# Kernel tuning notes

Measured on AMD Instinct MI355X. Metric: run time of the kernel, lower is better.

The kernel has to match this reference:

```python
"""One hybrid decoder layer with parallel head groups (Hymba-style integration).

Inputs:
  x : (BATCH, SEQ, D_MODEL) residual stream
  c : (BATCH, D_MODEL) per-sequence conditioning vector (speaker / style / task)
Output:
  (BATCH, SEQ, D_MODEL) updated residual stream

Layer = macaron half-step SwiGLU FFN -> parallel hybrid token mixer
        (stick-breaking attention heads || Conformer convolution channel groups)
        -> macaron half-step SwiGLU FFN.
Every sub-layer: sandwich RMSNorm (pre and post) with adaLN shift/scale/gate from c.
"""
import jax, jax.numpy as jnp
from jax import lax

D_MODEL = 1024
BATCH = 4
SEQ = 8192
DEPTH = 1

ATTN_WIDTH = D_MODEL // 2
HEAD_DIM = 64
N_HEADS = ATTN_WIDTH // HEAD_DIM
CONV_WIDTH_CH = D_MODEL - ATTN_WIDTH
CONV_KERNEL = 31
D_FF = 2816
Q_BLOCK = 128
N_SUBLAYERS = 3
MIX_IN = 3 * ATTN_WIDTH + 2 * CONV_WIDTH_CH
RMS_EPS = 1e-6
LN_EPS = 1e-5


def rms_norm(x, g, eps=RMS_EPS):
    xf = x.astype(jnp.float32)
    y = xf * lax.rsqrt(jnp.mean(xf * xf, axis=-1, keepdims=True) + eps)
    return (y * g.astype(jnp.float32)).astype(x.dtype)


def layer_norm(x, g, b, eps=LN_EPS):
    xf = x.astype(jnp.float32)
    mu = jnp.mean(xf, axis=-1, keepdims=True)
    var = jnp.mean(jnp.square(xf - mu), axis=-1, keepdims=True)
    y = (xf - mu) * lax.rsqrt(var + eps)
    return (y * g.astype(jnp.float32) + b.astype(jnp.float32)).astype(x.dtype)


def modulate(h, shift, scale):
    return h * (1.0 + scale[:, None, :]) + shift[:, None, :]


def swiglu_ffn(h, w_in, w_out):
    gate, up = jnp.split(h @ w_in, 2, axis=-1)
    return (jax.nn.silu(gate) * up) @ w_out


def stick_breaking_attention(q, k, v):
    """q,k,v: (B,H,S,Dh). Strictly causal stick-breaking attention, no softmax, no positions.
    A[t,s] = sigmoid(z_ts) * prod_{s<j<t} (1 - sigmoid(z_tj)), z = q.k/sqrt(d), s < t.
    """
    seq = q.shape[2]
    scale = HEAD_DIM ** -0.5
    qf = q.astype(jnp.float32) * scale
    kf = k.astype(jnp.float32)
    vf = v.astype(jnp.float32)
    outs = []
    for start in range(0, seq, Q_BLOCK):
        end = start + Q_BLOCK
        q_blk = qf[:, :, start:end]
        k_ctx = kf[:, :, :end]
        v_ctx = vf[:, :, :end]
        z = jnp.einsum('bhqd,bhkd->bhqk', q_blk, k_ctx)
        q_pos = jnp.arange(start, end)[:, None]
        k_pos = jnp.arange(end)[None, :]
        strict = k_pos < q_pos
        log_one_minus = jnp.where(strict, jax.nn.log_sigmoid(-z), 0.0)
        after = lax.cumsum(log_one_minus, axis=3, reverse=True) - log_one_minus
        log_w = jax.nn.log_sigmoid(z) + after
        w = jnp.where(strict, jnp.exp(log_w), 0.0)
        outs.append(jnp.einsum('bhqk,bhkd->bhqd', w, v_ctx))
    return jnp.concatenate(outs, axis=2).astype(q.dtype)


def causal_depthwise_conv(u, w, b):
    y = lax.conv_general_dilated(
        u, w[:, None, :].astype(u.dtype), window_strides=(1,),
        padding=[(CONV_KERNEL - 1, 0)],
        dimension_numbers=('NWC', 'WIO', 'NWC'),
        feature_group_count=u.shape[-1])
    return y + b


def hybrid_mixer(h, w_in_mix, g_attn_out, conv_w, conv_b, conv_ln_g, conv_ln_b, w_out_mix):
    bsz, seq, _ = h.shape
    proj = h @ w_in_mix
    q, k, v, cv, cg = jnp.split(
        proj, [ATTN_WIDTH, 2 * ATTN_WIDTH, 3 * ATTN_WIDTH, 3 * ATTN_WIDTH + CONV_WIDTH_CH], axis=-1)

    def heads(t):
        return t.reshape(bsz, seq, N_HEADS, HEAD_DIM).transpose(0, 2, 1, 3)

    a = stick_breaking_attention(heads(q), heads(k), heads(v))
    a = rms_norm(a, g_attn_out[:, None, :])
    a = a.transpose(0, 2, 1, 3).reshape(bsz, seq, ATTN_WIDTH)

    u = cv * jax.nn.sigmoid(cg)
    u = causal_depthwise_conv(u, conv_w, conv_b)
    u = jax.nn.silu(layer_norm(u, conv_ln_g, conv_ln_b))

    return jnp.concatenate([a, u], axis=-1) @ w_out_mix


def sandwich_sublayer(x, g_pre, g_post, shift, scale, gate, res_w, fn):
    h = modulate(rms_norm(x, g_pre), shift, scale)
    y = rms_norm(fn(h), g_post)
    return x + res_w * (1.0 + gate[:, None, :]) * y


def setup_inputs(seed: int = 0) -> dict:
    key = jax.random.key(seed)
    ks = jax.random.split(key, 24)
    f32 = jnp.float32

    def nrm(k, shape, s):
        return jax.random.normal(k, shape, f32) * s

    def gain(k, n):
        return 1.0 + 0.02 * jax.random.normal(k, (n,), f32)

    return {
        "x": jax.random.normal(ks[0], (BATCH, SEQ, D_MODEL), f32),
        "c": jax.random.normal(ks[1], (BATCH, D_MODEL), f32),
        "w_ada": nrm(ks[2], (D_MODEL, 3 * N_SUBLAYERS * D_MODEL), 0.1 * D_MODEL ** -0.5),
        "b_ada": nrm(ks[3], (3 * N_SUBLAYERS * D_MODEL,), 0.02),
        "g_pre_ff1": gain(ks[4], D_MODEL),
        "g_post_ff1": gain(ks[5], D_MODEL),
        "ff1_w_in": nrm(ks[6], (D_MODEL, 2 * D_FF), D_MODEL ** -0.5),
        "ff1_w_out": nrm(ks[7], (D_FF, D_MODEL), D_FF ** -0.5),
        "g_pre_mix": gain(ks[8], D_MODEL),
        "g_post_mix": gain(ks[9], D_MODEL),
        "w_in_mix": nrm(ks[10], (D_MODEL, MIX_IN), D_MODEL ** -0.5),
        "g_attn_out": 1.0 + 0.02 * jax.random.normal(ks[11], (N_HEADS, HEAD_DIM), f32),
        "conv_w": nrm(ks[12], (CONV_KERNEL, CONV_WIDTH_CH), CONV_KERNEL ** -0.5),
        "conv_b": nrm(ks[13], (CONV_WIDTH_CH,), 0.02),
        "conv_ln_g": gain(ks[14], CONV_WIDTH_CH),
        "conv_ln_b": nrm(ks[15], (CONV_WIDTH_CH,), 0.02),
        "w_out_mix": nrm(ks[16], (D_MODEL, D_MODEL), D_MODEL ** -0.5),
        "g_pre_ff2": gain(ks[17], D_MODEL),
        "g_post_ff2": gain(ks[18], D_MODEL),
        "ff2_w_in": nrm(ks[19], (D_MODEL, 2 * D_FF), D_MODEL ** -0.5),
        "ff2_w_out": nrm(ks[20], (D_FF, D_MODEL), D_FF ** -0.5),
    }


def reference(x, c, w_ada, b_ada, g_pre_ff1, g_post_ff1, ff1_w_in, ff1_w_out,
              g_pre_mix, g_post_mix, w_in_mix, g_attn_out, conv_w, conv_b,
              conv_ln_g, conv_ln_b, w_out_mix, g_pre_ff2, g_post_ff2,
              ff2_w_in, ff2_w_out):
    mod = (jax.nn.silu(c) @ w_ada + b_ada).reshape(c.shape[0], N_SUBLAYERS, 3, D_MODEL)
    h = x
    for _layer in range(DEPTH):
        h = sandwich_sublayer(
            h, g_pre_ff1, g_post_ff1, mod[:, 0, 0], mod[:, 0, 1], mod[:, 0, 2], 0.5,
            lambda t: swiglu_ffn(t, ff1_w_in, ff1_w_out))
        h = sandwich_sublayer(
            h, g_pre_mix, g_post_mix, mod[:, 1, 0], mod[:, 1, 1], mod[:, 1, 2], 1.0,
            lambda t: hybrid_mixer(t, w_in_mix, g_attn_out, conv_w, conv_b,
                                   conv_ln_g, conv_ln_b, w_out_mix))
        h = sandwich_sublayer(
            h, g_pre_ff2, g_post_ff2, mod[:, 2, 0], mod[:, 2, 1], mod[:, 2, 2], 0.5,
            lambda t: swiglu_ffn(t, ff2_w_in, ff2_w_out))
    return h
```

## Files before the change

kernel.hip:

```cpp
#include <hip/hip_runtime.h>
#include <hip/hip_cooperative_groups.h>
#include <cstdio>
#include <cstdint>
namespace cg = cooperative_groups;
namespace pg8 {
#define PG8_LAS __attribute__((address_space(3)))
typedef unsigned short bf16_t;
typedef short bf16x8 __attribute__((ext_vector_type(8)));
typedef float f32x4 __attribute__((ext_vector_type(4)));
typedef unsigned u32x4 __attribute__((ext_vector_type(4)));
constexpr int BM = 256, BK = 64, HALF = 128, HTB = HALF * BK * 2  , STAGE_BYTES = 8 * HTB, NXCD = 8, WGM = 8;

__host__ __device__ __forceinline__ int lds_byte(int r, int c) { const int st = (r >> 4) * 2 + (c >> 5), rr = r & 15, cc = c & 31, ob = rr * 64 + cc * 2; return st * 1024 + (ob ^ (((ob >> 9) & 1) << 5)); }
__host__ __device__ __forceinline__ void stage_rc(int b, int& R, int& C) { const int st = b / 1024, sb = b % 1024, swz = sb ^ (((sb >> 9) & 1) << 5); R = (st >> 1) * 16 + swz / 64; C = (st & 1) * 32 + (swz % 64) / 2; }
__host__ __device__ __forceinline__ int perm32(int rho) { const int n = rho >> 4, i = rho & 15; return 8 * (i >> 2) + 4 * n + (i & 3); }

struct Unit { int pm, pn; };
struct Gemm { const bf16_t* A; const bf16_t* Bt; int M, N, K; };

struct StaticOrder {
    int nM, nN, nwg, G, c;
    __host__ __device__ void init(int M, int N, int G_, int c_) { nM = M / BM; nN = N / BM; nwg = nM * nN; G = G_; c = c_; }
    __host__ __device__ bool next(int i, Unit& u) const {
        const long L = (long)i * G + c; if (L >= nwg) return false;
        int wgid = (int)L; { const int q = nwg / NXCD, r = nwg % NXCD, xcd = wgid % NXCD, off = wgid / NXCD; wgid = (xcd < r ? xcd * (q + 1) : r * (q + 1) + (xcd - r) * q) + off; }
        const int nig = WGM * nN, gid = wgid / nig, fm = gid * WGM, gsz = (nM - fm) < WGM ? (nM - fm) : WGM;
        u.pm = fm + ((wgid % nig) % gsz); u.pn = (wgid % nig) / gsz; return true;
    }
    __device__ __forceinline__ void a_ready(const Unit&) const {}
    __device__ __forceinline__ void done(const Unit&) const {}
};

__device__ __forceinline__ unsigned cvt_pk_bf16(float lo, float hi) { unsigned r; asm volatile("v_cvt_pk_bf16_f32 %0, %1, %2" : "=v"(r) : "v"(lo), "v"(hi)); return r; }
typedef float f32x2 __attribute__((ext_vector_type(2)));
__device__ __forceinline__ float fast_sigmoid(float v) { return __builtin_amdgcn_rcpf(1.0f + __builtin_amdgcn_exp2f(-1.4426950408889634f * v)); }
struct EpiPlain {
    static constexpr bool PERM = true, AFTER_DRAIN = false;
    bf16_t* O; int ldc; float scale;
    __device__ __forceinline__ void operator()(const f32x4 (&acc)[2][2][4][2], const Unit& u, int wr, int wc, int fr, int fq) const {
        const int row0 = u.pm * BM + wr * 64 + fr, col0 = u.pn * BM + wc * 32 + 8 * fq;
#pragma unroll
        for (int ai = 0; ai < 2; ++ai)
#pragma unroll
            for (int m = 0; m < 4; ++m) { bf16_t* rowp = O + (size_t)(row0 + ai * HALF + m * 16) * ldc + col0;
#pragma unroll
                for (int bj = 0; bj < 2; ++bj) { const f32x4 v0 = acc[ai][bj][m][0] * scale, v1 = acc[ai][bj][m][1] * scale;
                    u32x4 w; w.x = cvt_pk_bf16(v0[0], v0[1]); w.y = cvt_pk_bf16(v0[2], v0[3]); w.z = cvt_pk_bf16(v1[0], v1[1]); w.w = cvt_pk_bf16(v1[2], v1[3]);
                    *(u32x4*)(rowp + bj * HALF) = w; } }
    }
};
struct EpiSwiGLU {
    static constexpr bool PERM = true, AFTER_DRAIN = false;
    bf16_t* O; int ldc;
    __device__ __forceinline__ void operator()(const f32x4 (&acc)[2][2][4][2], const Unit& u, int wr, int wc, int fr, int fq) const {
        const int row0 = u.pm * BM + wr * 64 + fr, col0 = u.pn * HALF + wc * 32 + 8 * fq;
#pragma unroll
        for (int ai = 0; ai < 2; ++ai)
#pragma unroll
            for (int m = 0; m < 4; ++m) { bf16_t* rowp = O + (size_t)(row0 + ai * HALF + m * 16) * ldc + col0;
                f32x4 r[2];
#pragma unroll
                for (int n = 0; n < 2; ++n) { const f32x4 g = acc[ai][0][m][n], up = acc[ai][1][m][n];
#pragma unroll
                    for (int e = 0; e < 4; ++e) r[n][e] = g[e] * fast_sigmoid(g[e]) * up[e]; }
                u32x4 w; w.x = cvt_pk_bf16(r[0][0], r[0][1]); w.y = cvt_pk_bf16(r[0][2], r[0][3]); w.z = cvt_pk_bf16(r[1][0], r[1][1]); w.w = cvt_pk_bf16(r[1][2], r[1][3]);
                *(u32x4*)rowp = w; }
    }
};
struct EpiMix {
    static constexpr bool PERM = true, AFTER_DRAIN = false;
    bf16_t *Q, *Kb, *U;
    __device__ __forceinline__ void operator()(const f32x4 (&acc)[2][2][4][2], const Unit& u, int wr, int wc, int fr, int fq) const {
        const int row0 = u.pm * BM + wr * 64 + fr;
        if (u.pn < 4) {
            bf16_t* base = (u.pn < 2) ? Q : Kb; const float sc = (u.pn < 2) ? 0.125f : 1.0f; const int col0 = (u.pn & 1) * BM + wc * 32 + 8 * fq;
#pragma unroll
            for (int ai = 0; ai < 2; ++ai)
#pragma unroll
                for (int m = 0; m < 4; ++m) { bf16_t* rowp = base + (size_t)(row0 + ai * HALF + m * 16) * 512 + col0;
#pragma unroll
                    for (int bj = 0; bj < 2; ++bj) { const f32x4 v0 = acc[ai][bj][m][0] * sc, v1 = acc[ai][bj][m][1] * sc;
                        u32x4 w; w.x = cvt_pk_bf16(v0[0], v0[1]); w.y = cvt_pk_bf16(v0[2], v0[3]); w.z = cvt_pk_bf16(v1[0], v1[1]); w.w = cvt_pk_bf16(v1[2], v1[3]);
                        *(u32x4*)(rowp + bj * HALF) = w; } }
        } else {
            const int col0 = (u.pn - 4) * HALF + wc * 32 + 8 * fq;
#pragma unroll
            for (int ai = 0; ai < 2; ++ai)
#pragma unroll
                for (int m = 0; m < 4; ++m) { bf16_t* rowp = U + (size_t)(row0 + ai * HALF + m * 16) * 512 + col0;
                    f32x4 r[2];
#pragma unroll
                    for (int n = 0; n < 2; ++n) { const f32x4 cv = acc[ai][0][m][n], cgt = acc[ai][1][m][n];
#pragma unroll
                        for (int e = 0; e < 4; ++e) r[n][e] = cv[e] * fast_sigmoid(cgt[e]); }
                    u32x4 w; w.x = cvt_pk_bf16(r[0][0], r[0][1]); w.y = cvt_pk_bf16(r[0][2], r[0][3]); w.z = cvt_pk_bf16(r[1][0], r[1][1]); w.w = cvt_pk_bf16(r[1][2], r[1][3]);
                    *(u32x4*)rowp = w; }
        }
    }
};
template <class Epi, class Sched, bool ALIGN_EPI = false, bool SP2 = false>
__device__ __forceinline__ void gemm_phase(PG8_LAS unsigned char* lds, const Gemm g, const Sched& S, const Epi& E) {
    int tid_ = threadIdx.x; asm volatile("" : "+v"(tid_));
    const int tid = tid_, wid = __builtin_amdgcn_readfirstlane(tid >> 6), lane = tid & 63, wr = wid >> 2, wc = wid & 3, fr = lane & 15, fq = lane >> 4;
    const int K = g.K, nt = K / BK;
    unsigned voffA[2], voffB[2];
#pragma unroll
    for (int i = 0; i < 2; ++i) { int R, C; stage_rc(tid * 16 + i * 8192, R, C); const int Rb = Epi::PERM ? ((R & ~31) + perm32(R & 31)) : R;
        voffA[i] = (unsigned)(R * K + C) * 2u; voffB[i] = (unsigned)(Rb * K + C) * 2u; }
    const size_t kstep = (size_t)(BK * 2);
    const size_t hstep = (size_t)HALF * K * 2;
    const size_t tstep = 2 * hstep;
    const unsigned ldsw = (unsigned)wid * 1024u;
    const int aoff = lds_byte(wr * 64 + fr, fq * 8), boff = lds_byte(wc * 32 + fr, fq * 8);
#define PG8_SA(b, h) (((b) * 2 + (h)) * HTB)
#define PG8_SB(b, h) ((4 + (b) * 2 + (h)) * HTB)
#define PG8_STAGE(bufoff, gbase, voff) do { _Pragma("unroll") for (int _i = 0; _i < 2; ++_i) \
        __builtin_amdgcn_global_load_lds((const unsigned*)((const char*)(gbase) + (voff)[_i]), (PG8_LAS unsigned*)(lds + (bufoff) + ldsw + _i * 8192), 16, 0, 0); } while (0)
#define PG8_LDA(dst, b, h) do { _Pragma("unroll") for (int m = 0; m < 4; ++m) _Pragma("unroll") for (int k = 0; k < 2; ++k) dst[m][k] = *(const PG8_LAS bf16x8*)(lds + PG8_SA(b, h) + aoff + m * 2048 + k * 1024); } while (0)
#define PG8_LDB(dst, b, h) do { _Pragma("unroll") for (int n = 0; n < 2; ++n) _Pragma("unroll") for (int k = 0; k < 2; ++k) dst[n][k] = *(const PG8_LAS bf16x8*)(lds + PG8_SB(b, h) + boff + n * 2048 + k * 1024); } while (0)
#define PG8_MMA(ai, bj, At, Bt) do { __builtin_amdgcn_s_setprio(1); _Pragma("unroll") for (int m = 0; m < 4; ++m) _Pragma("unroll") for (int n = 0; n < 2; ++n) _Pragma("unroll") for (int k = 0; k < 2; ++k) \
        acc[ai][bj][m][n] = __builtin_amdgcn_mfma_f32_16x16x32_bf16(Bt[n][k], At[m][k], acc[ai][bj][m][n], 0, 0, 0); __builtin_amdgcn_s_setprio(0); } while (0)
#define PG8_WAIT_V(n) asm volatile("s_waitcnt vmcnt(" #n ")" ::: "memory")
#define PG8_WAIT_L(n) asm volatile("s_waitcnt lgkmcnt(" #n ")" ::: "memory")
#define PG8_BAR __builtin_amdgcn_s_barrier()
#define PG8_SCHED __builtin_amdgcn_sched_barrier(0)
    Unit cur, nxt; int ui = 0;
    if (!S.next(0, cur)) return;
    f32x4 acc[2][2][4][2];
#pragma unroll
    for (int a = 0; a < 2; ++a)
#pragma unroll
        for (int b = 0; b < 2; ++b)
#pragma unroll
            for (int m = 0; m < 4; ++m)
#pragma unroll
                for (int n = 0; n < 2; ++n) acc[a][b][m][n] = (f32x4){0.f, 0.f, 0.f, 0.f};
    bf16x8 At[4][2], B0[2][2], B1[2][2];
    const char* cA = (const char*)g.A + (size_t)cur.pm * tstep; const char* cB = (const char*)g.Bt + (size_t)cur.pn * tstep;
    S.a_ready(cur);
    if constexpr (SP2) {
        PG8_STAGE(PG8_SB(0, 0), cB, voffB); PG8_STAGE(PG8_SB(0, 1), cB + hstep, voffB); PG8_STAGE(PG8_SA(0, 0), cA, voffA); PG8_STAGE(PG8_SA(0, 1), cA + hstep, voffA);
        if (wr == 1) PG8_BAR;
        PG8_WAIT_V(2); PG8_BAR;
        PG8_STAGE(PG8_SB(1, 0), cB + kstep, voffB); PG8_STAGE(PG8_SA(1, 0), cA + kstep, voffA); PG8_STAGE(PG8_SB(1, 1), cB + hstep + kstep, voffB);
        PG8_WAIT_V(6); PG8_BAR;
    } else {
        PG8_STAGE(PG8_SB(0, 0), cB, voffB); PG8_STAGE(PG8_SA(0, 0), cA, voffA); PG8_STAGE(PG8_SB(0, 1), cB + hstep, voffB); PG8_STAGE(PG8_SA(0, 1), cA + hstep, voffA);
        if (wr == 1) PG8_BAR;
        PG8_WAIT_V(4); PG8_BAR;
        PG8_STAGE(PG8_SB(1, 0), cB + kstep, voffB); PG8_STAGE(PG8_SA(1, 0), cA + kstep, voffA); PG8_STAGE(PG8_SB(1, 1), cB + hstep + kstep, voffB);
        PG8_WAIT_V(6); PG8_BAR;
    }
    for (;;) {
        const bool has_next = S.next(ui + 1, nxt);
        const char* nA = has_next ? (const char*)g.A + (size_t)nxt.pm * tstep : cA; const char* nB = has_next ? (const char*)g.Bt + (size_t)nxt.pn * tstep : cB;
        for (int t = 0; t < nt; t += 2) {
            const bool last = (t == nt - 2);
            const char* a1 = cA + (size_t)(t + 1) * kstep;
            const char* a2 = last ? nA : cA + (size_t)(t + 2) * kstep; const char* b2 = last ? nB : cB + (size_t)(t + 2) * kstep;
            const char* a3 = a2 + kstep; const char* b3 = b2 + kstep;
            if (last && has_next) S.a_ready(nxt);
            if constexpr (SP2) {
            PG8_LDB(B0, 0, 0); PG8_LDB(B1, 0, 1); PG8_SCHED; PG8_LDA(At, 0, 0); PG8_STAGE(PG8_SA(1, 1), a1 + hstep, voffA);
            PG8_WAIT_V(8); PG8_WAIT_L(0); PG8_BAR; PG8_MMA(0, 0, At, B0); PG8_MMA(0, 1, At, B1); PG8_BAR; PG8_SCHED;
            PG8_LDA(At, 0, 1); PG8_STAGE(PG8_SB(0, 0), b2, voffB); PG8_STAGE(PG8_SB(0, 1), b2 + hstep, voffB); PG8_STAGE(PG8_SA(0, 0), a2, voffA);
            PG8_WAIT_V(8); PG8_WAIT_L(0); PG8_BAR; PG8_MMA(1, 0, At, B0); PG8_MMA(1, 1, At, B1); PG8_BAR; PG8_SCHED;
            PG8_LDB(B0, 1, 0); PG8_LDB(B1, 1, 1); PG8_SCHED; PG8_LDA(At, 1, 0); PG8_STAGE(PG8_SA(0, 1), a2 + hstep, voffA);
            PG8_WAIT_V(8); PG8_WAIT_L(0); PG8_BAR; PG8_MMA(0, 0, At, B0); PG8_MMA(0, 1, At, B1); PG8_BAR; PG8_SCHED;
            PG8_LDA(At, 1, 1); PG8_STAGE(PG8_SB(1, 0), b3, voffB); PG8_STAGE(PG8_SB(1, 1), b3 + hstep, voffB); PG8_STAGE(PG8_SA(1, 0), a3, voffA);
            PG8_WAIT_V(8); PG8_WAIT_L(0); PG8_BAR; PG8_MMA(1, 0, At, B0); PG8_MMA(1, 1, At, B1); PG8_BAR; PG8_SCHED;
            } else {
            PG8_LDB(B0, 0, 0); PG8_SCHED; PG8_LDA(At, 0, 0); PG8_STAGE(PG8_SA(1, 1), a1 + hstep, voffA);
            PG8_WAIT_L(8); PG8_BAR; PG8_WAIT_L(0); PG8_MMA(0, 0, At, B0); PG8_BAR; PG8_SCHED;
            PG8_LDB(B1, 0, 1); PG8_STAGE(PG8_SB(0, 0), b2, voffB);
            PG8_BAR; PG8_WAIT_L(0); PG8_MMA(0, 1, At, B1); PG8_BAR;
            PG8_LDA(At, 0, 1); PG8_STAGE(PG8_SA(0, 0), a2, voffA);
            PG8_BAR; PG8_WAIT_L(0); PG8_MMA(1, 0, At, B0); PG8_BAR; PG8_SCHED;
            PG8_STAGE(PG8_SB(0, 1), b2 + hstep, voffB);
            PG8_WAIT_V(6); PG8_BAR; PG8_MMA(1, 1, At, B1); PG8_BAR;
            PG8_LDB(B0, 1, 0); PG8_SCHED; PG8_LDA(At, 1, 0); PG8_STAGE(PG8_SA(0, 1), a2 + hstep, voffA);
            PG8_WAIT_L(8); PG8_BAR; PG8_WAIT_L(0); PG8_MMA(0, 0, At, B0); PG8_BAR; PG8_SCHED;
            PG8_LDB(B1, 1, 1); PG8_STAGE(PG8_SB(1, 0), b3, voffB);
            PG8_BAR; PG8_WAIT_L(0); PG8_MMA(0, 1, At, B1); PG8_BAR;
            PG8_LDA(At, 1, 1); PG8_STAGE(PG8_SA(1, 0), a3, voffA);
            PG8_BAR; PG8_WAIT_L(0); PG8_MMA(1, 0, At, B0); PG8_BAR; PG8_SCHED;
            PG8_STAGE(PG8_SB(1, 1), b3 + hstep, voffB);
            PG8_WAIT_V(6); PG8_BAR; PG8_MMA(1, 1, At, B1); PG8_BAR;
            }
        }
        if constexpr (ALIGN_EPI) { if (wr == 0) PG8_BAR; }
        if constexpr (!Epi::AFTER_DRAIN) { E(acc, cur, wr, wc, fr, fq); S.done(cur); }
        if (!has_next) break;
#pragma unroll
        for (int a = 0; a < 2; ++a)
#pragma unroll
            for (int b = 0; b < 2; ++b)
#pragma unroll
                for (int m = 0; m < 4; ++m)
#pragma unroll
                    for (int n = 0; n < 2; ++n) acc[a][b][m][n] = (f32x4){0.f, 0.f, 0.f, 0.f};
        cur = nxt; cA = nA; cB = nB; ++ui;
        if constexpr (ALIGN_EPI) { if (wr == 1) PG8_BAR; }
    }
    PG8_WAIT_V(0);
    if constexpr (!ALIGN_EPI) { if (wr == 0) PG8_BAR; }
    PG8_BAR;
    if constexpr (Epi::AFTER_DRAIN) { E.fused(acc, cur, wr, wc, fr, fq, lds, wid, lane); S.done(cur); }
#undef PG8_SA
#undef PG8_SB
#undef PG8_STAGE
#undef PG8_LDA
#undef PG8_LDB
#undef PG8_MMA
#undef PG8_WAIT_V
#undef PG8_WAIT_L
#undef PG8_BAR
#undef PG8_SCHED
}
}

constexpr int BATCH = 4, SEQ = 8192, D = 1024, M = BATCH * SEQ, DFF = 2816, AW = 512, NHEAD = 8, HD = 64, CK = 31, NMOD = 9 * D;
constexpr float RMS_EPS = 1e-6f, LN_EPS = 1e-5f;
constexpr int NWAVES = 8, NTHREADS = 512;
constexpr int LDS_BYTES = 147456;
constexpr int KCH = 16;
constexpr float STICK_EXIT = -110.0f;

constexpr size_t MiB = 1u << 20;
constexpr size_t WS_CTL = 0, WS_PART = 1 * MiB, WS_MODTAB = 4 * MiB;
constexpr size_t WS_W1IN = 8 * MiB, WS_W1OUT = 19 * MiB, WS_WMIXA = 25 * MiB, WS_WMIXV = 29 * MiB, WS_WMO = 30 * MiB, WS_W2IN = 32 * MiB, WS_W2OUT = 43 * MiB;
constexpr size_t WS_H = 64 * MiB, WS_Y = 128 * MiB, WS_ACT = 192 * MiB, WS_Q = 192 * MiB, WS_K = 224 * MiB, WS_VT = 256 * MiB, WS_U = 288 * MiB, WS_CAT = 368 * MiB, WS_END = 432 * MiB;

#define LAS __attribute__((address_space(3)))
typedef unsigned short bf16;
typedef float f32x4 __attribute__((ext_vector_type(4)));
typedef float f32x16 __attribute__((ext_vector_type(16)));
typedef short bf16x8 __attribute__((ext_vector_type(8)));
typedef short s16x4 __attribute__((ext_vector_type(4)));
typedef unsigned u32x2 __attribute__((ext_vector_type(2)));
typedef unsigned u32x4 __attribute__((ext_vector_type(4)));
typedef float f32x2_t __attribute__((ext_vector_type(2)));
typedef __bf16 bf16x2_t __attribute__((ext_vector_type(2)));
#define LDS_WAIT() asm volatile("s_waitcnt lgkmcnt(0)" ::: "memory")

__device__ __forceinline__ unsigned pk2(float lo, float hi) { f32x2_t v = {lo, hi}; bf16x2_t b = __builtin_convertvector(v, bf16x2_t); return __builtin_bit_cast(unsigned, b); }
__device__ __forceinline__ float bf_lo(unsigned u) { return __uint_as_float(u << 16); }
__device__ __forceinline__ float bf_hi(unsigned u) { return __uint_as_float(u & 0xffff0000u); }
__device__ __forceinline__ float wave_sum(float v) {
#pragma unroll
    for (int o = 1; o < 64; o <<= 1) v += __shfl_xor(v, o);
    return v;
}
__device__ __forceinline__ float rdlane(float v, int l) { return __uint_as_float((unsigned)__builtin_amdgcn_readlane((int)__float_as_uint(v), l)); }

__device__ __forceinline__ void tr_item(const float* __restrict__ W, int K, int N, bf16* dst, LAS float* scr, int k0, int n0, int lane) {
#pragma unroll 8
    for (int i = 0; i < 32; ++i) { const int kk = 2 * i + (lane >> 5); scr[kk * 33 + (lane & 31)] = W[(size_t)(k0 + kk) * N + n0 + (lane & 31)]; }
    LDS_WAIT(); asm volatile("" ::: "memory");
    const int c = lane & 7;
#pragma unroll
    for (int j = 0; j < 4; ++j) { const int n = (lane >> 3) + 8 * j; const LAS float* s = scr + (8 * c) * 33 + n;
        u32x4 o; o.x = pk2(s[0 * 33], s[1 * 33]); o.y = pk2(s[2 * 33], s[3 * 33]); o.z = pk2(s[4 * 33], s[5 * 33]); o.w = pk2(s[6 * 33], s[7 * 33]);
        *(u32x4*)(dst + (size_t)n * K + k0 + 8 * c) = o; }
    LDS_WAIT(); asm volatile("" ::: "memory");
}
__device__ __forceinline__ int ffin_row(int n0) { const int bj = n0 / DFF, c = n0 % DFF; return 256 * (c / 128) + 128 * bj + (c % 128); }
__device__ __forceinline__ void tr_matrix(int mat, int r, const float* const* in, unsigned char* ws, LAS float* scr, int lane) {
    if (mat == 0 || mat == 4) {
        const int nblk = 2 * DFF / 32, kb = r / nblk, nb = r % nblk, n0 = 32 * nb;
        bf16* dst = (bf16*)(ws + (mat == 0 ? WS_W1IN : WS_W2IN)) + (size_t)ffin_row(n0) * D;
        tr_item(in[mat == 0 ? 6 : 19], D, 2 * DFF, dst, scr, 64 * kb, n0, lane);
    } else if (mat == 1 || mat == 5) {
        const int nblk = D / 32, kb = r / nblk, nb = r % nblk, n0 = 32 * nb;
        bf16* dst = (bf16*)(ws + (mat == 1 ? WS_W1OUT : WS_W2OUT)) + (size_t)n0 * DFF;
        tr_item(in[mat == 1 ? 7 : 20], DFF, D, dst, scr, 64 * kb, n0, lane);
    } else if (mat == 2) {
        const int nblk = 2560 / 32, kb = r / nblk, nb = r % nblk, n0 = 32 * nb;
        bf16* dst;
        if (n0 < 1024) dst = (bf16*)(ws + WS_WMIXA) + (size_t)n0 * D;
        else if (n0 < 1536) dst = (bf16*)(ws + WS_WMIXV) + (size_t)(n0 - 1024) * D;
        else { const int c = n0 - 1536, bj = c / 512, cc = c % 512; dst = (bf16*)(ws + WS_WMIXA) + (size_t)(1024 + 256 * (cc / 128) + 128 * bj + (cc % 128)) * D; }
        tr_item(in[10], D, 2560, dst, scr, 64 * kb, n0, lane);
    } else {
        const int nblk = D / 32, kb = r / nblk, nb = r % nblk, n0 = 32 * nb;
        bf16* dst = (bf16*)(ws + WS_WMO) + (size_t)n0 * D;
        tr_item(in[16], D, D, dst, scr, 64 * kb, n0, lane);
    }
}
__device__ __forceinline__ void ada_item(int r, const float* __restrict__ cvec, const float* __restrict__ w_ada, float* part, int lane) {
    const int cgp = r / KCH, kc = r % KCH, n = 64 * cgp + lane;
    float sc[4], acc[4];
#pragma unroll
    for (int b = 0; b < 4; ++b) { const float v = cvec[b * D + 64 * kc + lane]; sc[b] = v / (1.0f + __expf(-v)); acc[b] = 0.f; }
    const float* wp = w_ada + (size_t)(64 * kc) * NMOD + n;
#pragma unroll
    for (int kk = 0; kk < 64; ++kk) { const float w = wp[(size_t)kk * NMOD];
#pragma unroll
        for (int b = 0; b < 4; ++b) acc[b] += rdlane(sc[b], kk) * w; }
#pragma unroll
    for (int b = 0; b < 4; ++b) part[(size_t)(kc * 4 + b) * NMOD + n] = acc[b];
}
__device__ __forceinline__ void p0_prologue(const float* const* in, unsigned char* ws, LAS unsigned char* lds, int wave, int lane) {
    LAS float* scr = (LAS float*)(lds + wave * 16384);
    const int gw = blockIdx.x * NWAVES + wave, NGW = gridDim.x * NWAVES;
    constexpr int I_IN = (D / 64) * (2 * DFF / 32), I_OUT = (DFF / 64) * (D / 32), I_MIX = (D / 64) * (2560 / 32), I_MO = (D / 64) * (D / 32);
    constexpr int NTR = 2 * I_IN + 2 * I_OUT + I_MIX + I_MO, NADA = (NMOD / 64) * KCH;
    for (int it = gw; it < NTR + NADA; it += NGW) {
        int r = it;
        if (r < I_IN) { tr_matrix(0, r, in, ws, scr, lane); continue; } r -= I_IN;
        if (r < I_OUT) { tr_matrix(1, r, in, ws, scr, lane); continue; } r -= I_OUT;
        if (r < I_MIX) { tr_matrix(2, r, in, ws, scr, lane); continue; } r -= I_MIX;
        if (r < I_MO) { tr_matrix(3, r, in, ws, scr, lane); continue; } r -= I_MO;
        if (r < I_IN) { tr_matrix(4, r, in, ws, scr, lane); continue; } r -= I_IN;
        if (r < I_OUT) { tr_matrix(5, r, in, ws, scr, lane); continue; } r -= I_OUT;
#ifndef NO_ADA
        ada_item(r, in[1], in[2], (float*)(ws + WS_PART), lane);
#endif
    }
}

template <bool HAS_Y, bool HAS_H>
__device__ __forceinline__ void norm_pass(const float* xin, const bf16* y, float* xout, bf16* h, const float* gate, const float* gpost, float rw,
                                          const float* gpre, const float* scale, const float* shift, int rowbeg, int wave, int lane) {
    f32x4 A[4], B[4], C[4];
#pragma unroll
    for (int j = 0; j < 4; ++j) { const int c = 4 * lane + 256 * j;
        if (HAS_Y) { const f32x4 g = *(const f32x4*)(gate + c), gp = *(const f32x4*)(gpost + c); A[j] = (g + 1.0f) * gp * rw; }
        if (HAS_H) { const f32x4 s = *(const f32x4*)(scale + c), gp = *(const f32x4*)(gpre + c); B[j] = (s + 1.0f) * gp; C[j] = *(const f32x4*)(shift + c); } }
    for (int i = 0; i < 16; ++i) {
        const size_t row = (size_t)(rowbeg + wave * 16 + i);
        f32x4 x[4]; u32x2 yv[4];
#pragma unroll
        for (int j = 0; j < 4; ++j) x[j] = *(const f32x4*)(xin + row * D + 4 * lane + 256 * j);
        if (HAS_Y) {
#pragma unroll
            for (int j = 0; j < 4; ++j) yv[j] = *(const u32x2*)(y + row * D + 4 * lane + 256 * j);
            f32x4 yf[4]; float ss = 0.f;
#pragma unroll
            for (int j = 0; j < 4; ++j) { yf[j] = (f32x4){bf_lo(yv[j].x), bf_hi(yv[j].x), bf_lo(yv[j].y), bf_hi(yv[j].y)}; ss += (yf[j].x * yf[j].x + yf[j].y * yf[j].y) + (yf[j].z * yf[j].z + yf[j].w * yf[j].w); }
            const float r = 1.0f / sqrtf(wave_sum(ss) * (1.0f / D) + RMS_EPS);
#pragma unroll
            for (int j = 0; j < 4; ++j) { x[j] = x[j] + A[j] * yf[j] * r; *(f32x4*)(xout + row * D + 4 * lane + 256 * j) = x[j]; }
        }
        if (HAS_H) {
            float ss = 0.f;
#pragma unroll
            for (int j = 0; j < 4; ++j) ss += (x[j].x * x[j].x + x[j].y * x[j].y) + (x[j].z * x[j].z + x[j].w * x[j].w);
            const float r = 1.0f / sqrtf(wave_sum(ss) * (1.0f / D) + RMS_EPS);
#pragma unroll
            for (int j = 0; j < 4; ++j) { const f32x4 o = x[j] * r * B[j] + C[j]; u32x2 w; w.x = pk2(o.x, o.y); w.y = pk2(o.z, o.w); *(u32x2*)(h + row * D + 4 * lane + 256 * j) = w; }
        }
    }
}

__device__ __forceinline__ void conv_group(int grp, const bf16* U, bf16* cat, const LAS float* cw, const float* conv_b, const float* ln_g, const float* ln_b, int lane) {
    const int tok0 = grp * 4, s0 = tok0 % SEQ;
    float acc[4][8], ww[4][8];
#pragma unroll
    for (int i = 0; i < 4; ++i)
#pragma unroll
        for (int e = 0; e < 8; ++e) { acc[i][e] = 0.f; ww[i][e] = 0.f; }
    const bf16* up = U + (size_t)tok0 * AW + 8 * lane;
#pragma unroll 4
    for (int j = 0; j < 36; ++j) {
#pragma unroll
        for (int e = 0; e < 8; ++e) { ww[3][e] = ww[2][e]; ww[2][e] = ww[1][e]; ww[1][e] = ww[0][e]; }
        if (j < CK) { const f32x4 w0 = *(const LAS f32x4*)(cw + j * AW + 8 * lane), w1 = *(const LAS f32x4*)(cw + j * AW + 8 * lane + 4);
#pragma unroll
            for (int e = 0; e < 4; ++e) { ww[0][e] = w0[e]; ww[0][4 + e] = w1[e]; }
        } else {
#pragma unroll
            for (int e = 0; e < 8; ++e) ww[0][e] = 0.f; }
        float xr[8];
        if (s0 - 30 + j >= 0 && j < 34) { const u32x4 v = *(const u32x4*)(up + (ptrdiff_t)(j - 30) * AW);
            xr[0] = bf_lo(v.x); xr[1] = bf_hi(v.x); xr[2] = bf_lo(v.y); xr[3] = bf_hi(v.y); xr[4] = bf_lo(v.z); xr[5] = bf_hi(v.z); xr[6] = bf_lo(v.w); xr[7] = bf_hi(v.w);
        } else {
#pragma unroll
            for (int e = 0; e < 8; ++e) xr[e] = 0.f; }
#pragma unroll
        for (int i = 0; i < 4; ++i)
#pragma unroll
            for (int e = 0; e < 8; ++e) acc[i][e] += ww[i][e] * xr[e];
    }
    const f32x4 b0 = *(const f32x4*)(conv_b + 8 * lane), b1 = *(const f32x4*)(conv_b + 8 * lane + 4);
    const f32x4 g0 = *(const f32x4*)(ln_g + 8 * lane), g1 = *(const f32x4*)(ln_g + 8 * lane + 4);
    const f32x4 lb0 = *(const f32x4*)(ln_b + 8 * lane), lb1 = *(const f32x4*)(ln_b + 8 * lane + 4);
#pragma unroll
    for (int i = 0; i < 4; ++i) {
        float v[8]; float s = 0.f;
#pragma unroll
        for (int e = 0; e < 8; ++e) { v[e] = acc[i][e] + (e < 4 ? b0[e] : b1[e - 4]); s += v[e]; }
        const float mean = wave_sum(s) * (1.0f / AW); float q = 0.f;
#pragma unroll
        for (int e = 0; e < 8; ++e) { v[e] -= mean; q += v[e] * v[e]; }
        const float rstd = 1.0f / sqrtf(wave_sum(q) * (1.0f / AW) + LN_EPS);
        float o[8];
#pragma unroll
        for (int e = 0; e < 8; ++e) { const float t = v[e] * rstd * (e < 4 ? g0[e] : g1[e - 4]) + (e < 4 ? lb0[e] : lb1[e - 4]); o[e] = t * pg8::fast_sigmoid(t); }
        u32x4 w; w.x = pk2(o[0], o[1]); w.y = pk2(o[2], o[3]); w.z = pk2(o[4], o[5]); w.w = pk2(o[6], o[7]);
        *(u32x4*)(cat + (size_t)(tok0 + i) * D + AW + 8 * lane) = w;
    }
}

__device__ __forceinline__ int crow(int r, int hi) { return (r & 3) + 8 * (r >> 2) + 4 * hi; }
__device__ __forceinline__ void attn_unit(const bf16* __restrict__ Q, const bf16* __restrict__ K, const bf16* __restrict__ VT, bf16* cat, const float* __restrict__ g_attn, int b, int h, int qb, int lane) {
    const int r32 = lane & 31, hi = lane >> 5;
    const size_t rowbase = (size_t)b * SEQ;
    const int t0 = qb * 32;
    bf16x8 qf[4];
    { const bf16* qp = Q + (rowbase + t0 + r32) * AW + h * HD + 8 * hi;
#pragma unroll
      for (int d0 = 0; d0 < 4; ++d0) qf[d0] = *(const bf16x8*)(qp + 16 * d0); }
    f32x16 o0, o1;
#pragma unroll
    for (int r = 0; r < 16; ++r) { o0[r] = 0.f; o1[r] = 0.f; }
    float carry = 0.f;
    for (int kb = qb; kb >= 0; --kb) {
        const int s0 = kb * 32;
        const bf16* kp = K + (rowbase + s0 + r32) * AW + h * HD + 8 * hi;
        bf16x8 kf[4];
#pragma unroll
        for (int d0 = 0; d0 < 4; ++d0) kf[d0] = *(const bf16x8*)(kp + 16 * d0);
        const bf16* vp = VT + (size_t)(h * HD + r32) * M + rowbase + s0 + 4 * hi;
        s16x4 va[2][2][2];
#pragma unroll
        for (int db = 0; db < 2; ++db)
#pragma unroll
            for (int ks = 0; ks < 2; ++ks) { va[db][ks][0] = *(const s16x4*)(vp + (size_t)db * 32 * M + 16 * ks); va[db][ks][1] = *(const s16x4*)(vp + (size_t)db * 32 * M + 16 * ks + 8); }
        f32x16 p;
#pragma unroll
        for (int r = 0; r < 16; ++r) p[r] = 0.f;
#pragma unroll
        for (int d0 = 0; d0 < 4; ++d0) p = __builtin_amdgcn_mfma_f32_32x32x16_bf16(kf[d0], qf[d0], p, 0, 0, 0);
        const bool diag = (kb == qb);
        float L[16];
#pragma unroll
        for (int r = 0; r < 16; ++r) { const float z = p[r];
            const float sp = fmaxf(z, 0.f) + 0.6931471805599453f * __builtin_amdgcn_logf(1.0f + __builtin_amdgcn_exp2f(-1.4426950408889634f * fabsf(z)));
            const bool valid = !diag || (crow(r, hi) < r32);
            L[r] = valid ? -sp : 0.f; }
        float E[4], O[4];
#pragma unroll
        for (int c = 0; c < 4; ++c) { const float gs = (L[4 * c] + L[4 * c + 1]) + (L[4 * c + 2] + L[4 * c + 3]);
            auto rr = __builtin_amdgcn_permlane32_swap(__float_as_uint(gs), __float_as_uint(gs), false, false);
            E[c] = __uint_as_float(rr[0]); O[c] = __uint_as_float(rr[1]); }
        float T[4]; T[3] = 0.f; T[2] = E[3] + O[3]; T[1] = T[2] + (E[2] + O[2]); T[0] = T[1] + (E[1] + O[1]);
        const float total = T[0] + (E[0] + O[0]);
        float w[16];
#pragma unroll
        for (int c = 0; c < 4; ++c) {
            const float after = carry + T[c] + (hi == 0 ? O[c] : 0.f);
            const float s3 = L[4 * c + 3] + after, s2 = L[4 * c + 2] + s3, s1 = L[4 * c + 1] + s2, s0_ = L[4 * c] + s1;
            const float ss[4] = {s0_, s1, s2, s3};
#pragma unroll
            for (int i = 0; i < 4; ++i) { const int r = 4 * c + i; const bool valid = !diag || (crow(r, hi) < r32);
                const float e = __builtin_amdgcn_exp2f(1.4426950408889634f * (p[r] + ss[i]));
                w[r] = valid ? e : 0.f; }
        }
        carry += total;
#pragma unroll
        for (int ks = 0; ks < 2; ++ks) {
            u32x4 pw; pw.x = pk2(w[8 * ks], w[8 * ks + 1]); pw.y = pk2(w[8 * ks + 2], w[8 * ks + 3]); pw.z = pk2(w[8 * ks + 4], w[8 * ks + 5]); pw.w = pk2(w[8 * ks + 6], w[8 * ks + 7]);
            const bf16x8 pb = __builtin_bit_cast(bf16x8, pw);
            const bf16x8 a0 = __builtin_shufflevector(va[0][ks][0], va[0][ks][1], 0, 1, 2, 3, 4, 5, 6, 7);
            const bf16x8 a1 = __builtin_shufflevector(va[1][ks][0], va[1][ks][1], 0, 1, 2, 3, 4, 5, 6, 7);
            o0 = __builtin_amdgcn_mfma_f32_32x32x16_bf16(a0, pb, o0, 0, 0, 0);
            o1 = __builtin_amdgcn_mfma_f32_32x32x16_bf16(a1, pb, o1, 0, 0, 0);
        }
        if (__all(carry < STICK_EXIT)) break;
    }
    float ss = 0.f;
#pragma unroll
    for (int r = 0; r < 16; ++r) ss += o0[r] * o0[r] + o1[r] * o1[r];
    { auto rr = __builtin_amdgcn_permlane32_swap(__float_as_uint(ss), __float_as_uint(ss), false, false); ss = __uint_as_float(rr[0]) + __uint_as_float(rr[1]); }
    const float rstd = 1.0f / sqrtf(ss * (1.0f / HD) + RMS_EPS);
    bf16* op = cat + (rowbase + t0 + r32) * D + h * HD + 4 * hi;
    const float* gp = g_attn + h * HD + 4 * hi;
#pragma unroll
    for (int c = 0; c < 4; ++c) {
        const f32x4 ga = *(const f32x4*)(gp + 8 * c), gb = *(const f32x4*)(gp + 32 + 8 * c);
        u32x2 wa, wb;
        wa.x = pk2(o0[4 * c] * rstd * ga.x, o0[4 * c + 1] * rstd * ga.y); wa.y = pk2(o0[4 * c + 2] * rstd * ga.z, o0[4 * c + 3] * rstd * ga.w);
        wb.x = pk2(o1[4 * c] * rstd * gb.x, o1[4 * c + 1] * rstd * gb.y); wb.y = pk2(o1[4 * c + 2] * rstd * gb.z, o1[4 * c + 3] * rstd * gb.w);
        *(u32x2*)(op + 8 * c) = wa; *(u32x2*)(op + 32 + 8 * c) = wb;
    }
}

struct Args { const float* in[21]; float* out; unsigned char* ws; };
__global__ void __launch_bounds__(NTHREADS, 2) fwd_megakernel(Args args) {
    extern __shared__ __attribute__((aligned(16))) unsigned char lds_raw[];
    LAS unsigned char* lds = (LAS unsigned char*)lds_raw;
    cg::grid_group grid = cg::this_grid();
    const int tid = threadIdx.x, lane = tid & 63, wave = __builtin_amdgcn_readfirstlane(tid >> 6);
    const int G = gridDim.x, bid = blockIdx.x;
    unsigned char* ws = args.ws;
    const float* const* in = args.in;
    bf16* Hb = (bf16*)(ws + WS_H); bf16* Yb = (bf16*)(ws + WS_Y); bf16* ACT = (bf16*)(ws + WS_ACT);
    bf16* Qb = (bf16*)(ws + WS_Q); bf16* Kb = (bf16*)(ws + WS_K); bf16* VT = (bf16*)(ws + WS_VT); bf16* Ub = (bf16*)(ws + WS_U); bf16* CAT = (bf16*)(ws + WS_CAT);
    float* part = (float*)(ws + WS_PART); float* modtab = (float*)(ws + WS_MODTAB);
    const int rowbeg = bid * (M / 256), batch = rowbeg / SEQ;
#define GRID_BAR() grid.sync()
#define FRESH_LANE() ({ int l_ = lane; asm volatile("" : "+v"(l_)); l_; })
#define MODV(sub, j) (modtab + ((size_t)batch * 9 + (sub) * 3 + (j)) * D)

    p0_prologue(in, ws, lds, wave, FRESH_LANE());
    GRID_BAR();

    {
        if (tid < 36) { const int f4 = bid * 36 + tid;
            const int bb = f4 / (NMOD / 4), off = (f4 % (NMOD / 4)) * 4;
            f32x4 s = *(const f32x4*)(in[3] + off);
#pragma unroll
            for (int kc = 0; kc < KCH; ++kc) s = s + *(const f32x4*)(part + (size_t)(kc * 4 + bb) * NMOD + off);
            *(f32x4*)(modtab + (size_t)bb * NMOD + off) = s; }
        LAS float* ml = (LAS float*)lds;
        { const int off = tid * 4; f32x4 s = *(const f32x4*)(in[3] + off);
#pragma unroll
          for (int kc = 0; kc < KCH; ++kc) s = s + *(const f32x4*)(part + (size_t)(kc * 4 + batch) * NMOD + off);
          *(LAS f32x4*)(ml + off) = s; }
        __syncthreads();
        norm_pass<false, true>(in[0], nullptr, nullptr, Hb, nullptr, nullptr, 0.f, in[4], (const float*)(ml + D), (const float*)ml, rowbeg, wave, FRESH_LANE());
    }
    GRID_BAR();

    { pg8::Gemm g{Hb, (const bf16*)(ws + WS_W1IN), M, 2 * DFF, D}; pg8::StaticOrder S; S.init(M, 2 * DFF, G, bid);
      pg8::EpiSwiGLU E{ACT, DFF};
      pg8::gemm_phase<pg8::EpiSwiGLU, pg8::StaticOrder, true, true>(lds, g, S, E); }
    GRID_BAR();
    { pg8::Gemm g{ACT, (const bf16*)(ws + WS_W1OUT), M, D, DFF}; pg8::StaticOrder S; S.init(M, D, G, bid);
      pg8::EpiPlain E{Yb, D, 1.0f};
      pg8::gemm_phase<pg8::EpiPlain, pg8::StaticOrder, true, true>(lds, g, S, E); }
    GRID_BAR();
    norm_pass<true, true>(in[0], Yb, args.out, Hb, MODV(0, 2), in[5], 0.5f, in[8], MODV(1, 1), MODV(1, 0), rowbeg, wave, FRESH_LANE());
    GRID_BAR();
    { pg8::Gemm g{Hb, (const bf16*)(ws + WS_WMIXA), M, 2048, D}; pg8::StaticOrder S; S.init(M, 2048, G, bid);
      pg8::EpiMix E{Qb, Kb, Ub};
      pg8::gemm_phase<pg8::EpiMix, pg8::StaticOrder, true, true>(lds, g, S, E); }
    { pg8::Gemm g{(const bf16*)(ws + WS_WMIXV), Hb, AW, M, D}; pg8::StaticOrder S; S.init(AW, M, G, bid);
      pg8::EpiPlain E{VT, M, 1.0f};
      pg8::gemm_phase<pg8::EpiPlain, pg8::StaticOrder, true, true>(lds, g, S, E); }
    GRID_BAR();
    {
        LAS float* cw = (LAS float*)lds;
        for (int i = tid; i < CK * AW / 4; i += NTHREADS) *(LAS f32x4*)(cw + 4 * i) = *(const f32x4*)(in[12] + 4 * i);
        __syncthreads();
        const int gw = bid * NWAVES + wave, NGW = G * NWAVES; const int lane6 = FRESH_LANE();
#ifndef NO_CONV
        for (int grp = gw; grp < M / 4; grp += NGW) conv_group(grp, Ub, CAT, cw, in[13], in[14], in[15], lane6);
#endif
        for (int v = bid; v < BATCH * NHEAD * 8; v += G) { const int bh = v >> 3, qb0 = 32 * (v & 7);
#ifndef NO_ATTN
            for (int j = 0; j < 4; ++j) attn_unit(Qb, Kb, VT, CAT, in[11], bh / NHEAD, bh % NHEAD, qb0 + 8 * j + wave, lane6);
#endif
        }
    }
    GRID_BAR();
    { pg8::Gemm g{CAT, (const bf16*)(ws + WS_WMO), M, D, D}; pg8::StaticOrder S; S.init(M, D, G, bid);
      pg8::EpiPlain E{Yb, D, 1.0f};
      pg8::gemm_phase<pg8::EpiPlain, pg8::StaticOrder, true, true>(lds, g, S, E); }
    GRID_BAR();
    norm_pass<true, true>(args.out, Yb, args.out, Hb, MODV(1, 2), in[9], 1.0f, in[17], MODV(2, 1), MODV(2, 0), rowbeg, wave, FRESH_LANE());
    GRID_BAR();
    { pg8::Gemm g{Hb, (const bf16*)(ws + WS_W2IN), M, 2 * DFF, D}; pg8::StaticOrder S; S.init(M, 2 * DFF, G, bid);
      pg8::EpiSwiGLU E{ACT, DFF};
      pg8::gemm_phase<pg8::EpiSwiGLU, pg8::StaticOrder, true, true>(lds, g, S, E); }
    GRID_BAR();
    { pg8::Gemm g{ACT, (const bf16*)(ws + WS_W2OUT), M, D, DFF}; pg8::StaticOrder S; S.init(M, D, G, bid);
      pg8::EpiPlain E{Yb, D, 1.0f};
      pg8::gemm_phase<pg8::EpiPlain, pg8::StaticOrder, true, true>(lds, g, S, E); }
    GRID_BAR();
    norm_pass<true, false>(args.out, Yb, args.out, nullptr, MODV(2, 2), in[18], 0.5f, nullptr, nullptr, nullptr, rowbeg, wave, FRESH_LANE());
}

extern "C" void kernel_launch(void* const* d_in, const int* in_sizes, int n_in, void* d_out, int out_size, void* d_ws, size_t ws_size, hipStream_t stream) {
    static int grid = 0;
    if (grid == 0) {
        if (n_in != 21 || in_sizes[0] != M * D || out_size != M * D || ws_size < WS_END) { fprintf(stderr, "kernel_launch: unexpected problem geometry (n_in %d, ws %zu)\n", n_in, ws_size); grid = -1; return; }
        int dev = 0, cus = 0, per_cu = 0;
        hipGetDevice(&dev); hipDeviceGetAttribute(&cus, hipDeviceAttributeMultiprocessorCount, dev);
        if (hipFuncSetAttribute((const void*)fwd_megakernel, hipFuncAttributeMaxDynamicSharedMemorySize, LDS_BYTES) != hipSuccess) { fprintf(stderr, "kernel_launch: hipFuncSetAttribute failed\n"); grid = -1; return; }
        hipOccupancyMaxActiveBlocksPerMultiprocessor(&per_cu, (const void*)fwd_megakernel, NTHREADS, LDS_BYTES);
        (void)hipGetLastError();
        if (per_cu < 1 || cus != 256) fprintf(stderr, "kernel_launch: note: occupancy %d blocks/CU, %d CUs\n", per_cu, cus);
        grid = 256;
    }
    if (grid < 0) return;
    Args a{};
    for (int i = 0; i < 21; ++i) a.in[i] = (const float*)d_in[i];
    a.out = (float*)d_out; a.ws = (unsigned char*)d_ws;
    void* kargs[] = {&a};
    hipError_t e = hipLaunchCooperativeKernel((const void*)fwd_megakernel, dim3(grid), dim3(NTHREADS), kargs, LDS_BYTES, stream);
    if (e != hipSuccess) fprintf(stderr, "kernel_launch: cooperative launch failed: %s\n", hipGetErrorString(e));
}
```

Measured before the change: 1.810 ms.

## Replace cooperative grid.sync with hierarchical per-XCD atomic barrier

Swaps the cooperative-groups grid barrier for a custom two-level barrier. Blocks first arrive on a per-XCD counter, then one leader per XCD arrives on a top-level counter, which is meant to cut cross-die atomic traffic and barrier latency between megakernel phases. The change adds a memset of the control region before every launch and a spin-timeout escape that could silently break ordering if it fires. It also relies on the XCC_ID hardware register to group blocks, and the first barrier is still grid.sync.

```diff
diff --git a/kernel.hip b/kernel.hip
--- a/kernel.hip
+++ b/kernel.hip
@@ -486,6 +486,74 @@
     }
 }
 
+#define XB_TMO      128
+#define XB_XCNT(j)  (256  + 64 * (j))
+#define XB_XSUB(j)  (1280 + 64 * (j))
+#define XB_XGEN(j)  (2304 + 64 * (j))
+#define XB_TOP      3328
+#define XB_TOPGEN   3392
+#define XCD_BAR_WORDS 3456
+#define XB_SPIN_CAP (1u << 18)
+
+__device__ __forceinline__ unsigned xb_ld(unsigned* p)              { return __hip_atomic_load(p, __ATOMIC_RELAXED, __HIP_MEMORY_SCOPE_AGENT); }
+__device__ __forceinline__ unsigned xb_add(unsigned* p, unsigned v) { return __hip_atomic_fetch_add(p, v, __ATOMIC_RELAXED, __HIP_MEMORY_SCOPE_AGENT); }
+__device__ __forceinline__ unsigned xb_xcc_id() { return (unsigned)__builtin_amdgcn_s_getreg((3 << 11) | 20) & 0xFu; }
+#define XB_SPIN(cond, bar) do { unsigned _sp = 0; while (cond) { __builtin_amdgcn_s_sleep(1); \
+    if ((++_sp & 255u) == 0u) { if (xb_ld(&(bar)[XB_TMO])) break; if (_sp > XB_SPIN_CAP) { atomicAdd(&(bar)[XB_TMO], 1u); break; } } } } while (0)
+
+struct XcdBarrier {
+    unsigned* bar; unsigned x;
+    volatile LAS unsigned* st;
+};
+
+__device__ __forceinline__ XcdBarrier xcd_barrier_post(unsigned* bar, volatile LAS unsigned* st) {
+    XcdBarrier b; b.bar = bar; b.x = xb_xcc_id(); b.st = st;
+    if (threadIdx.x == 0) (void)xb_add(&bar[XB_XCNT(b.x)], 1u);
+    return b;
+}
+__device__ __forceinline__ void xcd_barrier_complete(unsigned* bar, unsigned x, unsigned& nloc, unsigned& nx) {
+    const unsigned G = gridDim.x * gridDim.y * gridDim.z;
+    unsigned sum, cnt, mine, sp = 0u;
+    for (;;) {
+        sum = 0u; cnt = 0u; mine = 0u;
+#pragma unroll
+        for (unsigned j = 0; j < 16; ++j) { const unsigned c = xb_ld(&bar[XB_XCNT(j)]); sum += c; cnt += (c > 0u) ? 1u : 0u; mine = (j == x) ? c : mine; }
+        if (sum == G) break;
+        __builtin_amdgcn_s_sleep(1);
+        if ((++sp & 255u) == 0u) { if (xb_ld(&bar[XB_TMO])) break; if (sp > XB_SPIN_CAP) { atomicAdd(&bar[XB_TMO], 1u); break; } }
+    }
+    nloc = mine > 0u ? mine : 1u; nx = cnt > 0u ? cnt : 1u;
+}
+
+__device__ __forceinline__ void xcd_barrier(const XcdBarrier& b) {
+    asm volatile("s_waitcnt vmcnt(0)" ::: "memory");
+    __syncthreads();
+    if (threadIdx.x == 0) {
+        unsigned* bar = b.bar;
+        __builtin_amdgcn_s_waitcnt(0);
+        unsigned nloc = b.st[0], nx = b.st[1];
+        if (nloc == 0u) { xcd_barrier_complete(bar, b.x, nloc, nx); b.st[0] = nloc; b.st[1] = nx; }
+        const unsigned old = xb_add(&bar[XB_XSUB(b.x)], 1u);
+        const unsigned gen = old / nloc;
+        if (old + 1u == (gen + 1u) * nloc) {
+            __builtin_amdgcn_fence(__ATOMIC_RELEASE, "agent");
+            asm volatile("s_waitcnt vmcnt(0)" ::: "memory");
+            const unsigned og = xb_add(&bar[XB_TOP], 1u);
+            const unsigned tg = og / nx;
+            if (og + 1u == (tg + 1u) * nx) xb_add(&bar[XB_TOPGEN], 1u);
+            else XB_SPIN(xb_ld(&bar[XB_TOPGEN]) == tg, bar);
+            __builtin_amdgcn_fence(__ATOMIC_ACQUIRE, "agent");
+            xb_add(&bar[XB_XGEN(b.x)], 1u);
+            asm volatile("s_waitcnt vmcnt(0)" ::: "memory");
+        } else {
+            XB_SPIN(xb_ld(&bar[XB_XGEN(b.x)]) == gen, bar);
+            __builtin_amdgcn_fence(__ATOMIC_ACQUIRE, "agent");
+            asm volatile("s_waitcnt vmcnt(0)" ::: "memory");
+        }
+    }
+    __syncthreads();
+}
+
 struct Args { const float* in[21]; float* out; unsigned char* ws; };
 __global__ void __launch_bounds__(NTHREADS, 2) fwd_megakernel(Args args) {
     extern __shared__ __attribute__((aligned(16))) unsigned char lds_raw[];
@@ -498,13 +566,16 @@
     bf16* Hb = (bf16*)(ws + WS_H); bf16* Yb = (bf16*)(ws + WS_Y); bf16* ACT = (bf16*)(ws + WS_ACT);
     bf16* Qb = (bf16*)(ws + WS_Q); bf16* Kb = (bf16*)(ws + WS_K); bf16* VT = (bf16*)(ws + WS_VT); bf16* Ub = (bf16*)(ws + WS_U); bf16* CAT = (bf16*)(ws + WS_CAT);
     float* part = (float*)(ws + WS_PART); float* modtab = (float*)(ws + WS_MODTAB);
+    for (int u = tid; u < (LDS_BYTES - 131072) / 4; u += NTHREADS) ((LAS unsigned*)(lds + 131072))[u] = 0u;
+    __syncthreads();
+    XcdBarrier bar = xcd_barrier_post((unsigned*)(ws + WS_CTL), (volatile LAS unsigned*)(lds + 131072 + 64));
     const int rowbeg = bid * (M / 256), batch = rowbeg / SEQ;
-#define GRID_BAR() grid.sync()
+#define GRID_BAR() xcd_barrier(bar)
 #define FRESH_LANE() ({ int l_ = lane; asm volatile("" : "+v"(l_)); l_; })
 #define MODV(sub, j) (modtab + ((size_t)batch * 9 + (sub) * 3 + (j)) * D)
 
     p0_prologue(in, ws, lds, wave, FRESH_LANE());
-    GRID_BAR();
+    grid.sync();
 
     {
         if (tid < 36) { const int f4 = bid * 36 + tid;
@@ -585,6 +656,7 @@
         grid = 256;
     }
     if (grid < 0) return;
+    if (hipMemsetAsync((char*)d_ws + WS_CTL, 0, 16384, stream) != hipSuccess) { fprintf(stderr, "kernel_launch: memset failed\n"); return; }
     Args a{};
     for (int i = 0; i < 21; ++i) a.in[i] = (const float*)d_in[i];
     a.out = (float*)d_out; a.ws = (unsigned char*)d_ws;
```

Result: faster. 1.581 ms (-12.7%).
